# Optimization experiments

Measured on AMD Instinct MI355X. Metric: run time of the kernel, lower is better.

## Reference

```python
import math
import jax
import jax.numpy as jnp
from jax import lax

D_MODEL = 1024
BATCH = 2
SEQ = 8192
DEPTH = 4

GRID_W = 64
CTX_LEN = 256
D_MIX = D_MODEL
W_GROUP = D_MIX // 4
EPS = 1e-6
CONV_W = 3
ROPE_BASE = 10000.0

ML_HEADS = 4
ML_DH = W_GROUP // ML_HEADS
ML_CHUNK = 64

MLA_HEADS = 4
MLA_NOPE = 64
MLA_ROPE = 32
MLA_V = W_GROUP // MLA_HEADS
MLA_Q_LORA = 256
MLA_KV_LORA = 128
ATTN_BLOCK = 128

SSD_HEADDIM = 64
SSD_HEADS = W_GROUP // SSD_HEADDIM
SSD_GROUPS = 2
SSD_STATE = 128
SSD_CHUNK = 64

S5_GROUP = 16
S5_NGROUPS = W_GROUP // S5_GROUP
S5_STATE = 64

D_FF = 2816

ML_COLS = 4 * W_GROUP + 4 * ML_HEADS
MLA_COLS = MLA_Q_LORA + MLA_KV_LORA + MLA_ROPE
SSD_COLS = 2 * W_GROUP + 2 * SSD_GROUPS * SSD_STATE + 2 * SSD_HEADS
S5_COLS = W_GROUP
P_IN = ML_COLS + MLA_COLS + SSD_COLS + S5_COLS
SPLIT_IN = (ML_COLS, ML_COLS + MLA_COLS, ML_COLS + MLA_COLS + SSD_COLS)


def rmsnorm(x, g):
    x32 = x.astype(jnp.float32)
    y = x32 * lax.rsqrt(jnp.mean(x32 * x32, axis=-1, keepdims=True) + EPS)
    return (y * g.astype(jnp.float32)).astype(x.dtype)


def modulate(h, shift, scale):
    return h * (1 + scale) + shift


def dwconv(x, w, b=None):
    pad = (CONV_W - 1) // 2
    y = lax.conv_general_dilated(x, w[:, None, :].astype(x.dtype), window_strides=(1,),
                                 padding=((pad, pad),), dimension_numbers=('NWC', 'WIO', 'NWC'),
                                 feature_group_count=x.shape[-1])
    return y if b is None else y + b


def axial_rope_tables(n_tokens, dim):
    rows = n_tokens // GRID_W
    row = jnp.broadcast_to(jnp.arange(rows)[:, None], (rows, GRID_W)).reshape(-1).astype(jnp.float32)
    col = jnp.broadcast_to(jnp.arange(GRID_W)[None, :], (rows, GRID_W)).reshape(-1).astype(jnp.float32)
    n_freq = dim // 4
    inv = ROPE_BASE ** (-jnp.arange(n_freq, dtype=jnp.float32) / n_freq)
    ang = jnp.concatenate([row[:, None] * inv, col[:, None] * inv], axis=-1)
    return jnp.cos(ang), jnp.sin(ang)


def apply_rope(x, cos, sin):
    x1, x2 = jnp.split(x.astype(jnp.float32), 2, axis=-1)
    cs, sn = cos[:, None, :], sin[:, None, :]
    return jnp.concatenate([x1 * cs - x2 * sn, x1 * sn + x2 * cs], axis=-1).astype(x.dtype)


def mlstm_chunked(q, k, v, ig, lf, state):
    bsz, nh, T, dh = q.shape
    nc = T // ML_CHUNK

    def to_chunks(a):
        return jnp.moveaxis(a.reshape(a.shape[:2] + (nc, ML_CHUNK) + a.shape[3:]), 2, 0)

    mask = jnp.tril(jnp.ones((ML_CHUNK, ML_CHUNK), dtype=bool))

    def step(carry, blk):
        C, n, m = carry
        qb, kb, vb, ib, fb = blk
        b = jnp.cumsum(fb, axis=-1)
        dmat = jnp.where(mask, b[..., :, None] - b[..., None, :] + ib[..., None, :], -jnp.inf)
        inter = b + m[..., None]
        m_t = jnp.maximum(inter, jnp.max(dmat, axis=-1))
        w_inter = jnp.exp(inter - m_t)
        s = jnp.einsum('bhtd,bhsd->bhts', qb, kb) * jnp.exp(dmat - m_t[..., None])
        num = jnp.einsum('bhts,bhse->bhte', s, vb) + w_inter[..., None] * jnp.einsum('bhtd,bhde->bhte', qb, C)
        den = jnp.sum(s, axis=-1) + w_inter * jnp.einsum('bhtd,bhd->bht', qb, n)
        h = num / jnp.maximum(jnp.abs(den), jnp.exp(-m_t))[..., None]
        b_last = b[..., -1]
        w_log = b_last[..., None] - b + ib
        m_new = jnp.maximum(b_last + m, jnp.max(w_log, axis=-1))
        decay = jnp.exp(b_last + m - m_new)
        w_s = jnp.exp(w_log - m_new[..., None])
        C = decay[..., None, None] * C + jnp.einsum('bhs,bhsd,bhse->bhde', w_s, kb, vb)
        n = decay[..., None] * n + jnp.einsum('bhs,bhsd->bhd', w_s, kb)
        return (C, n, m_new), h

    state, h = lax.scan(step, state, tuple(to_chunks(a) for a in (q, k, v, ig, lf)))
    return jnp.moveaxis(h, 0, 2).reshape(bsz, nh, T, dh), state


def mlstm_mixer(pc, pl, gate_bias, norm_g):
    def prep(p):
        q, k, v, o, g = jnp.split(p, [W_GROUP, 2 * W_GROUP, 3 * W_GROUP, 4 * W_GROUP], axis=-1)
        bsz, T = p.shape[:2]

        def heads(a):
            return jnp.moveaxis(a.astype(jnp.float32).reshape(bsz, T, ML_HEADS, ML_DH), 2, 1)

        g = jnp.moveaxis(g.astype(jnp.float32).reshape(bsz, T, 4, ML_HEADS) + gate_bias, 1, 3)
        return heads(q), heads(k) * ML_DH ** -0.5, heads(v), o, g

    qc, kc, vc, oc, gc = prep(pc)
    ql, kl, vl, ol, gl = prep(pl)
    bsz = pl.shape[0]
    zero = (jnp.zeros((bsz, ML_HEADS, ML_DH, ML_DH), jnp.float32),
            jnp.zeros((bsz, ML_HEADS, ML_DH), jnp.float32),
            jnp.zeros((bsz, ML_HEADS), jnp.float32))
    flip = lambda a: jnp.flip(a, axis=2)
    hc_sum, hl_sum = 0.0, 0.0
    for d in range(2):
        ctx_args = (qc, kc, vc, gc[:, 2 * d], jax.nn.log_sigmoid(gc[:, 2 * d + 1]))
        lat_args = (ql, kl, vl, gl[:, 2 * d], jax.nn.log_sigmoid(gl[:, 2 * d + 1]))
        if d == 1:
            ctx_args = tuple(flip(a) for a in ctx_args)
            lat_args = tuple(flip(a) for a in lat_args)
        hc, st = mlstm_chunked(*ctx_args, zero)
        hl, _ = mlstm_chunked(*lat_args, st)
        if d == 1:
            hc, hl = flip(hc), flip(hl)
        hc_sum = hc_sum + hc
        hl_sum = hl_sum + hl

    def out(h, o):
        bsz_, _, T, _ = h.shape
        h = rmsnorm(jnp.moveaxis(h, 1, 2), norm_g.reshape(ML_HEADS, ML_DH)).reshape(bsz_, T, W_GROUP)
        return (h * jax.nn.sigmoid(o.astype(jnp.float32))).astype(o.dtype)

    return out(hc_sum, oc), out(hl_sum, ol)


def mla_mixer(pc, pl, q_norm, kv_norm, w_uq, w_ukv, cos, sin):
    scale = (MLA_NOPE + MLA_ROPE) ** -0.5

    def project(p, rotate):
        cq, ckv, kr = jnp.split(p, [MLA_Q_LORA, MLA_Q_LORA + MLA_KV_LORA], axis=-1)
        bsz, T = p.shape[:2]
        q = (rmsnorm(cq, q_norm) @ w_uq).reshape(bsz, T, MLA_HEADS, MLA_NOPE + MLA_ROPE)
        kv = (rmsnorm(ckv, kv_norm) @ w_ukv).reshape(bsz, T, MLA_HEADS, MLA_NOPE + MLA_V)
        q_nope, q_rope = jnp.split(q, [MLA_NOPE], axis=-1)
        k_nope, v = jnp.split(kv, [MLA_NOPE], axis=-1)
        kr = kr[:, :, None, :]
        if rotate:
            q_rope = apply_rope(q_rope, cos, sin)
            kr = apply_rope(kr, cos, sin)
        q = jnp.concatenate([q_nope, q_rope], axis=-1)
        k = jnp.concatenate([k_nope, jnp.broadcast_to(kr, k_nope.shape[:-1] + (MLA_ROPE,))], axis=-1)
        return q, k, v

    def attend(q, k, v):
        s = jnp.einsum('bqhd,bkhd->bhqk', q, k).astype(jnp.float32) * scale
        p = jax.nn.softmax(s, axis=-1).astype(v.dtype)
        return jnp.einsum('bhqk,bkhd->bqhd', p, v)

    qc, kc, vc = project(pc, False)
    ql, kl, vl = project(pl, True)
    bsz, Tc = pc.shape[:2]
    T = pl.shape[1]
    yc = attend(qc, kc, vc).reshape(bsz, Tc, W_GROUP)
    k_all = jnp.concatenate([kl, kc], axis=1)
    v_all = jnp.concatenate([vl, vc], axis=1)
    nb = T // ATTN_BLOCK
    qb = jnp.moveaxis(ql.reshape(bsz, nb, ATTN_BLOCK, MLA_HEADS, MLA_NOPE + MLA_ROPE), 1, 0)
    yl = lax.map(lambda qq: attend(qq, k_all, v_all), qb)
    yl = jnp.moveaxis(yl, 0, 1).reshape(bsz, T, W_GROUP)
    return yc, yl


def ssd_chunked(q, k, v, la, S):
    bsz, nh, T, _ = q.shape
    nc = T // SSD_CHUNK

    def to_chunks(a):
        return jnp.moveaxis(a.reshape(a.shape[:2] + (nc, SSD_CHUNK) + a.shape[3:]), 2, 0)

    mask = jnp.tril(jnp.ones((SSD_CHUNK, SSD_CHUNK), dtype=bool))

    def step(S, blk):
        qb, kb, vb, lb = blk
        cs = jnp.cumsum(lb, axis=-1)
        decay = jnp.exp(jnp.where(mask, cs[..., :, None] - cs[..., None, :], -jnp.inf))
        y = jnp.einsum('bhts,bhsp->bhtp', jnp.einsum('bhtn,bhsn->bhts', qb, kb) * decay, vb) \
            + jnp.exp(cs)[..., None] * jnp.einsum('bhtn,bhnp->bhtp', qb, S)
        w_s = jnp.exp(cs[..., -1:] - cs)
        S = jnp.exp(cs[..., -1])[..., None, None] * S + jnp.einsum('bhs,bhsn,bhsp->bhnp', w_s, kb, vb)
        return S, y

    S, y = lax.scan(step, S, tuple(to_chunks(a) for a in (q, k, v, la)))
    return jnp.moveaxis(y, 0, 2).reshape(bsz, nh, T, v.shape[-1]), S


def ssd_mixer(pc, pl, conv_w, conv_b, a_log, dt_bias, d_skip, norm_g):
    gn = SSD_GROUPS * SSD_STATE
    rep = SSD_HEADS // SSD_GROUPS

    def prep(p):
        z, xbc, dt = jnp.split(p, [W_GROUP, 2 * W_GROUP + 2 * gn], axis=-1)
        xbc = jax.nn.silu(dwconv(xbc, conv_w, conv_b)).astype(jnp.float32)
        xs, bm, cm = jnp.split(xbc, [W_GROUP, W_GROUP + gn], axis=-1)
        bsz, T = p.shape[:2]
        xs = jnp.moveaxis(xs.reshape(bsz, T, SSD_HEADS, SSD_HEADDIM), 2, 1)
        bm = jnp.repeat(jnp.moveaxis(bm.reshape(bsz, T, SSD_GROUPS, SSD_STATE), 2, 1), rep, axis=1)
        cm = jnp.repeat(jnp.moveaxis(cm.reshape(bsz, T, SSD_GROUPS, SSD_STATE), 2, 1), rep, axis=1)
        dt = jax.nn.softplus(dt.astype(jnp.float32).reshape(bsz, T, 2, SSD_HEADS) + dt_bias)
        return z, xs, bm, cm, jnp.moveaxis(dt, 1, 3)

    zc, xc, bc, cc, dtc = prep(pc)
    zl, xl, bl, cl, dtl = prep(pl)
    bsz = pl.shape[0]
    zero = jnp.zeros((bsz, SSD_HEADS, SSD_STATE, SSD_HEADDIM), jnp.float32)
    flip = lambda a: jnp.flip(a, axis=2)
    yc = d_skip[:, None, None] * xc
    yl = d_skip[:, None, None] * xl
    for d in range(2):
        A = -jnp.exp(a_log[d])[:, None]
        ctx_args = (cc, bc * dtc[:, d, ..., None], xc, dtc[:, d] * A)
        lat_args = (cl, bl * dtl[:, d, ..., None], xl, dtl[:, d] * A)
        if d == 1:
            ctx_args = tuple(flip(a) for a in ctx_args)
            lat_args = tuple(flip(a) for a in lat_args)
        hc, S = ssd_chunked(*ctx_args, zero)
        hl, _ = ssd_chunked(*lat_args, S)
        if d == 1:
            hc, hl = flip(hc), flip(hl)
        yc = yc + hc
        yl = yl + hl

    def out(y, z):
        bsz_, _, T, _ = y.shape
        y = jnp.moveaxis(y, 1, 2).reshape(bsz_, T, W_GROUP)
        return rmsnorm(y * jax.nn.silu(z.astype(jnp.float32)), norm_g).astype(z.dtype)

# ... rest of the reference not shown
```

## Files before the change

kernel.hip:

```cpp
#include <hip/hip_runtime.h>
#include <hip/hip_cooperative_groups.h>
#include <cstdio>
#include <cstdint>
namespace cg = cooperative_groups;

#ifndef PROBE_MASK
#define PROBE_MASK 63
#endif
#ifndef ZERO_FILL
#define ZERO_FILL 0
#endif
#ifndef MULTI_LAUNCH
#define MULTI_LAUNCH 0
#endif

typedef unsigned short bf16_t;
typedef short bf16x8 __attribute__((ext_vector_type(8)));
typedef float f32x4 __attribute__((ext_vector_type(4)));
typedef unsigned u32x4 __attribute__((ext_vector_type(4)));
typedef unsigned u32x2 __attribute__((ext_vector_type(2)));
#define DI __device__ __forceinline__
#define MFMA16(a, b, c) __builtin_amdgcn_mfma_f32_16x16x32_bf16((a), (b), (c), 0, 0, 0)

constexpr int NB = 2, T = 8192, TC = 256, NL = 4;
// ... 8 lines not shown
constexpr size_t SZ_WIN = (size_t)NL * 2816 * 1024 * 2, SZ_WUQ = (size_t)NL * 384 * 256 * 2, SZ_WUKV = (size_t)NL * 512 * 128 * 2,
                 SZ_WGLU = (size_t)NL * 256 * 256 * 2, SZ_WOUT = (size_t)NL * 1024 * 1024 * 2, SZ_WUP = (size_t)NL * 5632 * 1024 * 2,
                 SZ_WDN = (size_t)NL * 1024 * 2816 * 2, SZ_MOD = (size_t)NL * 3 * 6144 * 4, SZ_CTX = (size_t)512 * 1024 * 4,
                 SZ_HY = (size_t)NROW * 1024 * 2, SZ_GML = (size_t)NROW * 16 * 4, SZ_DTR = (size_t)NROW * 8 * 4, SZ_SSQ = (size_t)NROW * 4 * 4,
                 SZ_QRAW = (size_t)NROW * 384 * 2, SZ_KH = (size_t)NB * 4 * TALL * 64 * 2 + (size_t)NB * TALL * 32 * 2, SZ_VT = (size_t)NB * 4 * 64 * TALL * 2,
                 SZ_S5S = (size_t)NB * 16 * 2 * NCH * 128 * 4, SZ_MLM = (size_t)16 * NCH * 32 * 4, SZ_SSA = (size_t)16 * NCH * 32 * 4,
                 SZ_P = (size_t)NROW * PINP * 2, SZ_MLS = (size_t)16 * NCH * 4160 * 4, SZ_SSDS = (size_t)16 * NCH * 8192 * 4;
constexpr size_t OFF_WIN = 0, OFF_WUQ = OFF_WIN + SZ_WIN, OFF_WUKV = OFF_WUQ + SZ_WUQ, OFF_WGLU = OFF_WUKV + SZ_WUKV,
                 OFF_WOUT = OFF_WGLU + SZ_WGLU, OFF_WUP = OFF_WOUT + SZ_WOUT, OFF_WDN = OFF_WUP + SZ_WUP, OFF_MOD = OFF_WDN + SZ_WDN,
                 OFF_CTX = OFF_MOD + SZ_MOD, OFF_HY = OFF_CTX + SZ_CTX, OFF_GML = OFF_HY + SZ_HY, OFF_DTR = OFF_GML + SZ_GML,
                 OFF_SSQ = OFF_DTR + SZ_DTR, OFF_QRAW = OFF_SSQ + SZ_SSQ, OFF_KH = OFF_QRAW + SZ_QRAW, OFF_VT = OFF_KH + SZ_KH,
                 OFF_S5S = OFF_VT + SZ_VT, OFF_MLM = OFF_S5S + SZ_S5S, OFF_SSA = OFF_MLM + SZ_MLM,
                 OFF_R = ((OFF_SSA + SZ_SSA + 255) / 256) * 256, OFF_P = OFF_R, OFF_MLS = OFF_P + SZ_P, OFF_SSDS = OFF_MLS + SZ_MLS,
                 WS_NEED = OFF_SSDS + SZ_SSDS;
static_assert((size_t)NROW * 5632 * 2 <= SZ_P + SZ_MLS + SZ_SSDS, "UG overlay");

constexpr size_t OFF_KR = OFF_KH + (size_t)NB * 4 * TALL * 64 * 2;
struct Params {
  const float *x, *c, *ctx, *c_ctx, *w_mod, *b_mod, *norm1, *norm2, *w_in, *ml_gate_bias, *ml_norm, *mla_q_norm, *mla_kv_norm,
      *mla_w_uq, *mla_w_ukv, *ssd_conv_w, *ssd_conv_b, *ssd_a_log, *ssd_dt_bias, *ssd_d, *ssd_norm, *s5_a_re, *s5_a_im, *s5_log_dt,
      *s5_b_re, *s5_b_im, *s5_c_re, *s5_c_im, *s5_d, *s5_w_glu, *w_out, *ffn_w_up, *ffn_conv_w, *ffn_w_down, *final_norm;
  float* xb;
  char* ws;
  int ph_lo, ph_hi;
};

typedef __bf16 hbf16x2 __attribute__((ext_vector_type(2)));
typedef float f32x2 __attribute__((ext_vector_type(2)));
DI bf16_t f2bf(float x) { return __builtin_bit_cast(bf16_t, (__bf16)x); }
DI float bf2f(bf16_t v) { return __uint_as_float(((unsigned)v) << 16); }
DI unsigned pack2(float lo, float hi) { f32x2 v = {lo, hi}; return __builtin_bit_cast(unsigned, __builtin_convertvector(v, hbf16x2)); }
DI float bflo(unsigned w) { return __uint_as_float(w << 16); }
DI float bfhi(unsigned w) { return __uint_as_float(w & 0xffff0000u); }
DI float silu_f(float x) { return x / (1.f + __expf(-x)); }
DI float sigm_f(float x) { return 1.f / (1.f + __expf(-x)); }
DI float softplus_f(float x) { return fmaxf(x, 0.f) + log1pf(__expf(-fabsf(x))); }
DI float logsigm_f(float x) { return fminf(x, 0.f) - log1pf(__expf(-fabsf(x))); }
DI float gelu_tanh_f(float x) { float u = 0.7978845608f * (x + 0.044715f * x * x * x); return x * sigm_f(2.f * u); }
DI float wave_sum(float v) { for (int o = 32; o; o >>= 1) v += __shfl_xor(v, o); return v; }
DI float wave_max(float v) { for (int o = 32; o; o >>= 1) v = fmaxf(v, __shfl_xor(v, o)); return v; }
DI float wave_incl_scan(float v, int lane) { for (int o = 1; o < 64; o <<= 1) { float t = __shfl_up(v, o); if (lane >= o) v += t; } return v; }
DI float red16_max(float v) { v = fmaxf(v, __shfl_xor(v, 1)); v = fmaxf(v, __shfl_xor(v, 2)); v = fmaxf(v, __shfl_xor(v, 4)); v = fmaxf(v, __shfl_xor(v, 8)); return v; }
DI float red16_sum(float v) { v += __shfl_xor(v, 1); v += __shfl_xor(v, 2); v += __shfl_xor(v, 4); v += __shfl_xor(v, 8); return v; }
DI bf16x8 ld_frag(const bf16_t* p) { return *(const bf16x8*)p; }
DI bf16x8 mk_frag(unsigned a, unsigned b, unsigned c, unsigned d) { u32x4 u = {a, b, c, d}; return __builtin_bit_cast(bf16x8, u); }
DI bf16x8 frag_from_f32(const float* p, float sgn) {
  float4 a = *(const float4*)p, b = *(const float4*)(p + 4);
  return mk_frag(pack2(a.x * sgn, a.y * sgn), pack2(a.z * sgn, a.w * sgn), pack2(b.x * sgn, b.y * sgn), pack2(b.z * sgn, b.w * sgn));
}
DI int ltid() { int t = threadIdx.x; asm volatile("" : "+v"(t)); return t; }
DI int row_of(int b, int part, int t) { return part ? NLAT + b * TC + t : b * T + t; }

DI void tr_tile(const float* __restrict__ src, int K, int N, bf16_t* __restrict__ dst, const float* gain, int glo, int ghi, int tk, int tn, float* tile) {
  const int tid = ltid(), c = tid & 63, rq = tid >> 6;
  for (int rr = 0; rr < 16; ++rr) {
    const int r = rr * 4 + rq, k = tk * 64 + r, n = tn * 64 + c;
    float v = (n < N) ? src[(size_t)k * N + n] : 0.f;
    if (gain && k >= glo && k < ghi) v *= gain[k - glo];
    tile[r * 65 + c] = v;
  }
  __syncthreads();
  for (int cc = 0; cc < 16; ++cc) { const int n = cc * 4 + rq; dst[(size_t)(tn * 64 + n) * K + tk * 64 + c] = f2bf(tile[c * 65 + n]); }
  __syncthreads();
}

constexpr int TR_PER_LAYER = 3128, P0_TR = NL * TR_PER_LAYER, P0_MOD = NL * 96, P0_CPX = NLAT * 1024 / 4096, P0_CPC = 512 * 1024 / 4096;
constexpr int P0_ZERO = (int)((WS_NEED - OFF_HY + 65535) / 65536);
constexpr int P0_ITEMS = P0_TR + P0_MOD + P0_CPX + P0_CPC + (ZERO_FILL ? P0_ZERO : 0);

DI void p0_item(const Params& p, int item, char* smem) {
  const int tid = ltid();
  if (item < P0_TR) {
    const int l = item / TR_PER_LAYER; int t = item % TR_PER_LAYER; float* tile = (float*)smem;
    if (t < 704) { tr_tile(p.w_in + (size_t)l * 1024 * 2744, 1024, 2744, (bf16_t*)(p.ws + OFF_WIN) + (size_t)l * 2816 * 1024, nullptr, 0, 0, t / 44, t % 44, tile); return; }
    t -= 704;
    if (t < 24) { tr_tile(p.mla_w_uq + (size_t)l * 256 * 384, 256, 384, (bf16_t*)(p.ws + OFF_WUQ) + (size_t)l * 384 * 256, p.mla_q_norm + l * 256, 0, 256, t / 6, t % 6, tile); return; }
    t -= 24;
    if (t < 16) { tr_tile(p.mla_w_ukv + (size_t)l * 128 * 512, 128, 512, (bf16_t*)(p.ws + OFF_WUKV) + (size_t)l * 512 * 128, p.mla_kv_norm + l * 128, 0, 128, t / 8, t % 8, tile); return; }
    t -= 16;
    if (t < 16) { tr_tile(p.s5_w_glu + (size_t)l * 256 * 256, 256, 256, (bf16_t*)(p.ws + OFF_WGLU) + (size_t)l * 256 * 256, nullptr, 0, 0, t / 4, t % 4, tile); return; }
    t -= 16;
    if (t < 256) { tr_tile(p.w_out + (size_t)l * 1024 * 1024, 1024, 1024, (bf16_t*)(p.ws + OFF_WOUT) + (size_t)l * 1024 * 1024, p.ssd_norm + l * 256, 512, 768, t / 16, t % 16, tile); return; }
    t -= 256;
    if (t < 1408) { tr_tile(p.ffn_w_up + (size_t)l * 1024 * 5632, 1024, 5632, (bf16_t*)(p.ws + OFF_WUP) + (size_t)l * 5632 * 1024, nullptr, 0, 0, t / 88, t % 88, tile); return; }
    t -= 1408;
    tr_tile(p.ffn_w_down + (size_t)l * 2816 * 1024, 2816, 1024, (bf16_t*)(p.ws + OFF_WDN) + (size_t)l * 1024 * 2816, nullptr, 0, 0, t / 16, t % 16, tile);
    return;
  }
  item -= P0_TR;
  if (item < P0_MOD) {
    const int l = item / 96, cb = item % 96, cl = tid & 63, kq = tid >> 6;
    float* sv = (float*)smem;
    float* red = sv + 3072;
    for (int i = tid; i < 1024; i += 256) { sv[i] = silu_f(p.c[i]); sv[1024 + i] = silu_f(p.c[1024 + i]); sv[2048 + i] = silu_f(p.c_ctx[i]); }
    __syncthreads();
    const int col = cb * 64 + cl; const float* W = p.w_mod + (size_t)l * 1024 * 6144 + col;
    float a0 = 0.f, a1 = 0.f, a2 = 0.f;
#pragma unroll 8
    for (int k = kq * 256; k < kq * 256 + 256; ++k) { const float w = W[(size_t)k * 6144]; a0 += sv[k] * w; a1 += sv[1024 + k] * w; a2 += sv[2048 + k] * w; }
    red[(kq * 3 + 0) * 64 + cl] = a0; red[(kq * 3 + 1) * 64 + cl] = a1; red[(kq * 3 + 2) * 64 + cl] = a2;
    __syncthreads();
    if (tid < 192) {
      const int s = tid >> 6; const float bm = p.b_mod[l * 6144 + col];
      const float v = red[(0 * 3 + s) * 64 + cl] + red[(1 * 3 + s) * 64 + cl] + red[(2 * 3 + s) * 64 + cl] + red[(3 * 3 + s) * 64 + cl] + bm;
      ((float*)(p.ws + OFF_MOD))[(size_t)(l * 3 + s) * 6144 + col] = v;
    }
    __syncthreads();
    return;
  }
  item -= P0_MOD;
  if (item >= P0_CPX + P0_CPC) {
    item -= P0_CPX + P0_CPC;
    char* z = p.ws + OFF_HY + (size_t)item * 65536;
    const size_t lim = WS_NEED - OFF_HY - (size_t)item * 65536;
    for (int i = 0; i < 16; ++i) { const size_t o = (size_t)(i * 256 + tid) * 16; if (o < lim) *(u32x4*)(z + o) = (u32x4){0u, 0u, 0u, 0u}; }
    return;
  }
  const float* src; float* dst;
  if (item < P0_CPX) { src = p.x + (size_t)item * 4096; dst = p.xb + (size_t)item * 4096; }
  else { item -= P0_CPX; src = p.ctx + (size_t)item * 4096; dst = (float*)(p.ws + OFF_CTX) + (size_t)item * 4096; }
  for (int i = 0; i < 4; ++i) { const int o = (i * 256 + tid) * 4; *(float4*)(dst + o) = *(const float4*)(src + o); }
}

DI void norm_item(const Params& p, int l, int which, int item) {
  const int lane = ltid() & 63, w = __builtin_amdgcn_readfirstlane(ltid() >> 6), row = item * 4 + w;
  const float* x = row < NLAT ? p.xb + (size_t)row * 1024 : (const float*)(p.ws + OFF_CTX) + (size_t)(row - NLAT) * 1024;
  float4 v[4]; float ss = 0.f;
#pragma unroll
  for (int i = 0; i < 4; ++i) { v[i] = *(const float4*)(x + (i * 64 + lane) * 4); ss += v[i].x * v[i].x + v[i].y * v[i].y + v[i].z * v[i].z + v[i].w * v[i].w; }
  ss = wave_sum(ss);
  const float rstd = rsqrtf(ss * (1.f / 1024.f) + 1e-6f);
  const int s = row < NLAT ? row / T : 2;
  const float* g = (which ? p.norm2 : p.norm1) + l * 1024;
  const float* md = (const float*)(p.ws + OFF_MOD) + (size_t)(l * 3 + s) * 6144 + (which ? 3072 : 0);
  bf16_t* H = (bf16_t*)(p.ws + OFF_HY) + (size_t)row * 1024;
#pragma unroll
  for (int i = 0; i < 4; ++i) {
    const int k = (i * 64 + lane) * 4;
    const float4 g4 = *(const float4*)(g + k), sh = *(const float4*)(md + k), sc = *(const float4*)(md + 1024 + k);
    u32x2 o; o.x = pack2(v[i].x * rstd * g4.x * (1.f + sc.x) + sh.x, v[i].y * rstd * g4.y * (1.f + sc.y) + sh.y);
    o.y = pack2(v[i].z * rstd * g4.z * (1.f + sc.z) + sh.z, v[i].w * rstd * g4.w * (1.f + sc.w) + sh.w);
    *(u32x2*)(H + k) = o;
  }
}

template <int AMODE, class Epi>
DI void gemm_tile(const bf16_t* __restrict__ A, int lda, const bf16_t* __restrict__ Bt, int ldb, int K, int m0, int n0, char* smem, const float* ssq, Epi epi) {
  bf16_t* As = (bf16_t*)smem; bf16_t* Bs = As + 128 * 72;
  const int tid = ltid(), lane = tid & 63, w = __builtin_amdgcn_readfirstlane(tid >> 6), wm = w >> 1, wn = w & 1, l15 = lane & 15, g4 = lane >> 4;
  u32x4 ar[4], br[4]; float rs[4];
  const int r0 = tid >> 3, cc = tid & 7;
  const bf16_t* ap = A + (size_t)(m0 + r0) * lda + cc * 8;
  const bf16_t* bp = Bt + (size_t)(n0 + r0) * ldb + cc * 8;
  const size_t astep = (size_t)32 * lda, bstep = (size_t)32 * ldb;
  if (AMODE == 1) {
#pragma unroll
    for (int i = 0; i < 4; ++i) { const float* q = ssq + (m0 + r0 + 32 * i); rs[i] = rsqrtf((q[0] + q[NROW] + q[2 * NROW] + q[3 * NROW]) * (1.f / 256.f) + 1e-6f); }
  }
  f32x4 acc[4][4];
#pragma unroll
  for (int i = 0; i < 4; ++i)
#pragma unroll
    for (int j = 0; j < 4; ++j) acc[i][j] = (f32x4){0.f, 0.f, 0.f, 0.f};
#pragma unroll
  for (int i = 0; i < 4; ++i) { ar[i] = *(const u32x4*)(ap + i * astep); br[i] = *(const u32x4*)(bp + i * bstep); }
  const int nk = K >> 6;
  for (int kt = 0; kt < nk; ++kt) {
    if (AMODE == 1 && kt >= 8 && kt < 12) {
#pragma unroll
      for (int i = 0; i < 4; ++i) {
        const float s = rs[i]; u32x4 q = ar[i];
        q.x = pack2(bflo(q.x) * s, bfhi(q.x) * s); q.y = pack2(bflo(q.y) * s, bfhi(q.y) * s);
        q.z = pack2(bflo(q.z) * s, bfhi(q.z) * s); q.w = pack2(bflo(q.w) * s, bfhi(q.w) * s); ar[i] = q;
      }
    }
#pragma unroll
    for (int i = 0; i < 4; ++i) { *(u32x4*)(As + (r0 + 32 * i) * 72 + cc * 8) = ar[i]; *(u32x4*)(Bs + (r0 + 32 * i) * 72 + cc * 8) = br[i]; }
    __syncthreads();
    if (kt + 1 < nk) {
#pragma unroll
      for (int i = 0; i < 4; ++i) { ar[i] = *(const u32x4*)(ap + i * astep + (kt + 1) * 64); br[i] = *(const u32x4*)(bp + i * bstep + (kt + 1) * 64); }
    }
    __builtin_amdgcn_sched_barrier(0);
#pragma unroll
    for (int ks = 0; ks < 2; ++ks) {
      bf16x8 af[4], bfr[4];
#pragma unroll
      for (int i = 0; i < 4; ++i) { af[i] = ld_frag(As + (64 * wm + 16 * i + l15) * 72 + ks * 32 + g4 * 8); bfr[i] = ld_frag(Bs + (64 * wn + 16 * i + l15) * 72 + ks * 32 + g4 * 8); }
#pragma unroll
      for (int i = 0; i < 4; ++i)
#pragma unroll
        for (int j = 0; j < 4; ++j) acc[i][j] = MFMA16(bfr[j], af[i], acc[i][j]);
    }
    __syncthreads();
  }
#pragma unroll
  for (int i = 0; i < 4; ++i)
#pragma unroll
    for (int j = 0; j < 4; ++j) epi(m0 + 64 * wm + 16 * i + l15, n0 + 64 * wn + 16 * j + 4 * g4, acc[i][j]);
}

DI void store_bf4(bf16_t* dst, f32x4 v) { u32x2 o; o.x = pack2(v[0], v[1]); o.y = pack2(v[2], v[3]); *(u32x2*)dst = o; }

DI void gemm_in_item(const Params& p, int l, int item, char* smem) {
  const int mt = item / 22, nt = item % 22;
  bf16_t* P = (bf16_t*)(p.ws + OFF_P); float* GML = (float*)(p.ws + OFF_GML); float* DTR = (float*)(p.ws + OFF_DTR);
  gemm_tile<0>((const bf16_t*)(p.ws + OFF_HY), 1024, (const bf16_t*)(p.ws + OFF_WIN) + (size_t)l * 2816 * 1024, 1024, 1024, mt * 128, nt * 128, smem, nullptr,
               [&](int row, int col, f32x4 v) {
                 store_bf4(P + (size_t)row * PINP + col, v);
                 if (col >= 1024 && col < 1040) *(f32x4*)(GML + (size_t)row * 16 + (col - 1024)) = v;
                 if (col >= 2480 && col < 2488) *(f32x4*)(DTR + (size_t)row * 8 + (col - 2480)) = v;
               });
}

DI void tile_rstd(const bf16_t* P, int m0, int col0, int ncols, float* rst) {
  const int tid = ltid(), r = tid >> 1, hf = tid & 1, n = ncols >> 1;
  const bf16_t* src = P + (size_t)(m0 + r) * PINP + col0 + hf * n;
  float ss = 0.f;
  for (int c = 0; c < n; c += 8) { const u32x4 q = *(const u32x4*)(src + c);
    ss += bflo(q.x) * bflo(q.x) + bfhi(q.x) * bfhi(q.x) + bflo(q.y) * bflo(q.y) + bfhi(q.y) * bfhi(q.y) + bflo(q.z) * bflo(q.z) + bfhi(q.z) * bfhi(q.z) + bflo(q.w) * bflo(q.w) + bfhi(q.w) * bfhi(q.w); }
  ss += __shfl_xor(ss, 1);
  if (hf == 0) rst[r] = rsqrtf(ss / (float)ncols + 1e-6f);
  __syncthreads();
}
DI void qproj_item(const Params& p, int l, int item, char* smem) {
  const int mt = item / 3, nt = item % 3; const bf16_t* P = (const bf16_t*)(p.ws + OFF_P);
  float* rst = (float*)(smem + 36864);
  tile_rstd(P, mt * 128, C_CQ, 256, rst);
  bf16_t* Q = (bf16_t*)(p.ws + OFF_QRAW);
  gemm_tile<0>(P + C_CQ, PINP, (const bf16_t*)(p.ws + OFF_WUQ) + (size_t)l * 384 * 256, 256, 256, mt * 128, nt * 128, smem, nullptr,
               [&](int row, int col, f32x4 v) { const float r = rst[row - mt * 128]; store_bf4(Q + (size_t)row * 384 + col, v * r); });
  __syncthreads();
}
DI void kvproj_item(const Params& p, int l, int item, char* smem) {
  const int mt = item / 4, nt = item % 4; const bf16_t* P = (const bf16_t*)(p.ws + OFF_P);
  float* rst = (float*)(smem + 36864);
  tile_rstd(P, mt * 128, C_CKV, 128, rst);
  bf16_t* KH = (bf16_t*)(p.ws + OFF_KH); bf16_t* VT = (bf16_t*)(p.ws + OFF_VT);
  gemm_tile<0>(P + C_CKV, PINP, (const bf16_t*)(p.ws + OFF_WUKV) + (size_t)l * 512 * 128, 128, 128, mt * 128, nt * 128, smem, nullptr,
               [&](int row, int col, f32x4 v) {
                 const float r = rst[row - mt * 128]; v = v * r;
                 const int hh = col >> 7, dd = col & 127;
                 int b, tpos; if (row < NLAT) { b = row / T; tpos = row % T; } else { b = (row - NLAT) / TC; tpos = T + (row - NLAT) % TC; }
                 if (dd < 64) store_bf4(KH + ((size_t)(b * 4 + hh) * TALL + tpos) * 64 + dd, v);
                 else {
                   bf16_t* vp = VT + ((size_t)(b * 4 + hh) * 64 + (dd - 64)) * TALL + tpos;
                   vp[0] = f2bf(v[0]); vp[TALL] = f2bf(v[1]); vp[2 * TALL] = f2bf(v[2]); vp[3 * TALL] = f2bf(v[3]);
                 }
               });
  __syncthreads();
}
DI void rope_cs(int t, int i, float& cs, float& sn) {
  const int pos = (i < 8) ? (t >> 6) : (t & 63); const int f = i & 7;
  const float inv = exp2f(-(float)f * (13.287712379549449f / 8.f));
  const float ang = (float)pos * inv;
  cs = cosf(ang); sn = sinf(ang);
}
DI void ropek_item(const Params& p, int item) {
  const int row = item * 256 + ltid();
  const bf16_t* src = (const bf16_t*)(p.ws + OFF_P) + (size_t)row * PINP + C_KR;
  u32x4 q[4];
#pragma unroll
  for (int i = 0; i < 4; ++i) q[i] = *(const u32x4*)(src + i * 8);
  float v[32];
#pragma unroll
  for (int i = 0; i < 4; ++i) { v[i * 8 + 0] = bflo(q[i].x); v[i * 8 + 1] = bfhi(q[i].x); v[i * 8 + 2] = bflo(q[i].y); v[i * 8 + 3] = bfhi(q[i].y);
    v[i * 8 + 4] = bflo(q[i].z); v[i * 8 + 5] = bfhi(q[i].z); v[i * 8 + 6] = bflo(q[i].w); v[i * 8 + 7] = bfhi(q[i].w); }
  int b, tpos;
  if (row < NLAT) {
    b = row / T; tpos = row % T;
#pragma unroll
    for (int i = 0; i < 16; ++i) { float cs, sn; rope_cs(tpos, i, cs, sn); const float x1 = v[i], x2 = v[i + 16]; v[i] = x1 * cs - x2 * sn; v[i + 16] = x1 * sn + x2 * cs; }
  } else { b = (row - NLAT) / TC; tpos = T + (row - NLAT) % TC; }
  u32x4 o[4];
#pragma unroll
  for (int i = 0; i < 4; ++i) { o[i].x = pack2(v[i * 8], v[i * 8 + 1]); o[i].y = pack2(v[i * 8 + 2], v[i * 8 + 3]); o[i].z = pack2(v[i * 8 + 4], v[i * 8 + 5]); o[i].w = pack2(v[i * 8 + 6], v[i * 8 + 7]); }
  bf16_t* dst = (bf16_t*)(p.ws + OFF_KR) + ((size_t)b * TALL + tpos) * 32;
#pragma unroll
  for (int i = 0; i < 4; ++i) *(u32x4*)(dst + i * 8) = o[i];
}

DI void attn_item(const Params& p, int item, char* smem) {
  const int tid = ltid(), lane = tid & 63, w = __builtin_amdgcn_readfirstlane(tid >> 6), l15 = lane & 15, g4 = lane >> 4;
  int b, h, qt, latent;
  if (item < 512) { latent = 1; qt = item & 63; h = (item >> 6) & 3; b = item >> 8; }
  else { latent = 0; const int i2 = item - 512; qt = i2 & 1; h = (i2 >> 1) & 3; b = i2 >> 3; }
  const int qrow0 = latent ? b * T + qt * 128 : NLAT + b * TC + qt * 128;
  bf16_t* Qs = (bf16_t*)smem;
  bf16_t* Ks = (bf16_t*)smem;
  bf16_t* Vs = Ks + 64 * 104;
  const bf16_t* Qraw = (const bf16_t*)(p.ws + OFF_QRAW);
  const float qscale = 0.10206207261596577f * 1.4426950408889634f;
// ... 566 lines not shown
      for (int blk = 0; blk < 4; ++blk) {
        asm volatile("s_waitcnt lgkmcnt(0)" ::: "memory");
#pragma unroll 4
        for (int st = 0; st < 16; ++st) {
          const int step = blk * 16 + st, s = dir ? 63 - step : step;
          s5_step(q, us, s, xr, xi);
          xs[(s & 15) * 136 + lane] = f2bf(xr); xs[(s & 15) * 136 + 64 + lane] = f2bf(xi);
        }
        asm volatile("s_waitcnt lgkmcnt(0)" ::: "memory");
        f32x4 a = {0.f, 0.f, 0.f, 0.f};
#pragma unroll
        for (int ks = 0; ks < 4; ++ks) a = MFMA16(ld_frag(xs + l15 * 136 + ks * 32 + g4 * 8), cf[ks], a);
        const int ib = dir ? 3 - blk : blk;
        yt[ib] += a;
      }
    }
#pragma unroll
    for (int ib = 0; ib < 4; ++ib)
#pragma unroll
      for (int j = 0; j < 4; ++j) {
        const int tok = 16 * ib + 4 * g4 + j, ch = g * 16 + l15;
        const float u = bf2f(P[(size_t)(row0 + tok) * PINP + C_S5 + ch]);
        yg[tok * 264 + ch] = f2bf(gelu_tanh_f(yt[ib][j] + p.s5_d[l * 256 + ch] * u));
      }
  }
  __syncthreads();
  const bf16_t* Wg = (const bf16_t*)(p.ws + OFF_WGLU) + (size_t)l * 256 * 256;
  bf16_t* Y = (bf16_t*)(p.ws + OFF_HY);
#pragma unroll 1
  for (int ns = 0; ns < 4; ++ns) {
    f32x4 acc[4];
#pragma unroll
    for (int ms = 0; ms < 4; ++ms) acc[ms] = (f32x4){0.f, 0.f, 0.f, 0.f};
#pragma unroll
    for (int ks = 0; ks < 8; ++ks) {
      const bf16x8 wf = ld_frag(Wg + (size_t)(64 * w + 16 * ns + l15) * 256 + ks * 32 + g4 * 8);
#pragma unroll
      for (int ms = 0; ms < 4; ++ms) acc[ms] = MFMA16(wf, ld_frag(yg + (16 * ms + l15) * 264 + ks * 32 + g4 * 8), acc[ms]);
    }
#pragma unroll
    for (int ms = 0; ms < 4; ++ms) {
      const int tok = 16 * ms + l15, n0 = 64 * w + 16 * ns + 4 * g4;
      const u32x2 yv = *(const u32x2*)(yg + tok * 264 + n0);
      f32x4 o; o[0] = bflo(yv.x) * sigm_f(acc[ms][0]); o[1] = bfhi(yv.x) * sigm_f(acc[ms][1]); o[2] = bflo(yv.y) * sigm_f(acc[ms][2]); o[3] = bfhi(yv.y) * sigm_f(acc[ms][3]);
      store_bf4(Y + (size_t)(row0 + tok) * 1024 + 768 + n0, o);
    }
  }
  __syncthreads();
}

DI void outproj_item(const Params& p, int l, int item, char* smem) {
  const int mt = item >> 3, nt = item & 7;
  const float* MOD = (const float*)(p.ws + OFF_MOD);
  gemm_tile<1>((const bf16_t*)(p.ws + OFF_HY), 1024, (const bf16_t*)(p.ws + OFF_WOUT) + (size_t)l * 1024 * 1024, 1024, 1024, mt * 128, nt * 128, smem, (const float*)(p.ws + OFF_SSQ),
               [&](int row, int col, f32x4 v) {
                 const int s = row < NLAT ? row / T : 2;
                 const f32x4 gt = *(const f32x4*)(MOD + (size_t)(l * 3 + s) * 6144 + 2048 + col);
                 float* xp = row < NLAT ? p.xb + (size_t)row * 1024 + col : (float*)(p.ws + OFF_CTX) + (size_t)(row - NLAT) * 1024 + col;
                 *(f32x4*)xp = *(f32x4*)xp + gt * v;
               });
}
DI void ffnup_item(const Params& p, int l, int item, char* smem) {
  const int mt = item / 44, nt = item % 44;
  bf16_t* UG = (bf16_t*)(p.ws + OFF_R);
  gemm_tile<0>((const bf16_t*)(p.ws + OFF_HY), 1024, (const bf16_t*)(p.ws + OFF_WUP) + (size_t)l * 5632 * 1024, 1024, 1024, mt * 128, nt * 128, smem, nullptr,
               [&](int row, int col, f32x4 v) { store_bf4(UG + (size_t)row * 5632 + col, v); });
}
DI void act_item(const Params& p, int l, int item) {
  bf16_t* UG = (bf16_t*)(p.ws + OFF_R);
  const float* cw = p.ffn_conv_w + (size_t)l * 3 * DFF;
  for (int i = 0; i < 11; ++i) {
    const int id = ltid() + 256 * i, r = id / 352, cc = id % 352, row = item * 8 + r, k = cc * 8;
    int t, tl; if (row < NLAT) { t = row % T; tl = T; } else { t = (row - NLAT) % TC; tl = TC; }
    bf16_t* up = UG + (size_t)row * 5632 + k; const bf16_t* gp = up + DFF;
    const u32x4 z = {0u, 0u, 0u, 0u};
    const u32x4 u = *(const u32x4*)up, g0 = *(const u32x4*)gp, gm = t > 0 ? *(const u32x4*)(gp - 5632) : z, gn = t < tl - 1 ? *(const u32x4*)(gp + 5632) : z;
    const float uf[8] = {bflo(u.x), bfhi(u.x), bflo(u.y), bfhi(u.y), bflo(u.z), bfhi(u.z), bflo(u.w), bfhi(u.w)};
    const float a[8] = {bflo(gm.x), bfhi(gm.x), bflo(gm.y), bfhi(gm.y), bflo(gm.z), bfhi(gm.z), bflo(gm.w), bfhi(gm.w)};
    const float m[8] = {bflo(g0.x), bfhi(g0.x), bflo(g0.y), bfhi(g0.y), bflo(g0.z), bfhi(g0.z), bflo(g0.w), bfhi(g0.w)};
    const float n[8] = {bflo(gn.x), bfhi(gn.x), bflo(gn.y), bfhi(gn.y), bflo(gn.z), bfhi(gn.z), bflo(gn.w), bfhi(gn.w)};
    float o[8];
#pragma unroll
    for (int j = 0; j < 8; ++j) o[j] = silu_f(cw[k + j] * a[j] + cw[DFF + k + j] * m[j] + cw[2 * DFF + k + j] * n[j]) * uf[j];
    u32x4 ov; ov.x = pack2(o[0], o[1]); ov.y = pack2(o[2], o[3]); ov.z = pack2(o[4], o[5]); ov.w = pack2(o[6], o[7]);
    *(u32x4*)up = ov;
  }
}
DI void ffndown_item(const Params& p, int l, int item, char* smem) {
  const int mt = item >> 3, nt = item & 7;
  const float* MOD = (const float*)(p.ws + OFF_MOD);
  gemm_tile<0>((const bf16_t*)(p.ws + OFF_R), 5632, (const bf16_t*)(p.ws + OFF_WDN) + (size_t)l * 1024 * 2816, 2816, 2816, mt * 128, nt * 128, smem, nullptr,
               [&](int row, int col, f32x4 v) {
                 const int s = row < NLAT ? row / T : 2;
                 const f32x4 gt = *(const f32x4*)(MOD + (size_t)(l * 3 + s) * 6144 + 5120 + col);
                 float* xp = row < NLAT ? p.xb + (size_t)row * 1024 + col : (float*)(p.ws + OFF_CTX) + (size_t)(row - NLAT) * 1024 + col;
                 *(f32x4*)xp = *(f32x4*)xp + gt * v;
               });
}
DI void final_item(const Params& p, int item) {
  const int lane = ltid() & 63, w = __builtin_amdgcn_readfirstlane(ltid() >> 6), row = item * 4 + w;
  float* x = p.xb + (size_t)row * 1024;
  float4 v[4]; float ss = 0.f;
#pragma unroll
  for (int i = 0; i < 4; ++i) { v[i] = *(const float4*)(x + (i * 64 + lane) * 4); ss += v[i].x * v[i].x + v[i].y * v[i].y + v[i].z * v[i].z + v[i].w * v[i].w; }
  ss = wave_sum(ss);
  const float rstd = rsqrtf(ss * (1.f / 1024.f) + 1e-6f);
#pragma unroll
  for (int i = 0; i < 4; ++i) {
    const int k = (i * 64 + lane) * 4; const float4 g = *(const float4*)(p.final_norm + k);
    float4 o; o.x = v[i].x * rstd * g.x; o.y = v[i].y * rstd * g.y; o.z = v[i].z * rstd * g.z; o.w = v[i].w * rstd * g.w;
    *(float4*)(x + k) = o;
  }
}

constexpr int PPL = 12;
constexpr int N_PHASES = 2 + NL * PPL;
#define FOR_ITEMS(n) for (int it = blockIdx.x; it < (n); it += gridDim.x)

DI void run_phase(const Params& p, int ph, char* smem) {
  if (ph == 0) { FOR_ITEMS(P0_ITEMS) p0_item(p, it, smem); return; }
  if (ph == N_PHASES - 1) { FOR_ITEMS(NLAT / 4) final_item(p, it); return; }
  const int l = (ph - 1) / PPL, k = (ph - 1) % PPL;
  const int mtiles = (l == NL - 1) ? 128 : 132;
  switch (k) {
    case 0: FOR_ITEMS(NROW / 4) norm_item(p, l, 0, it); break;
    case 1: FOR_ITEMS(132 * 22) gemm_in_item(p, l, it, smem); break;
    case 2: FOR_ITEMS(2112) s5_p1(p, l, it, smem); break;
    case 3: {
      constexpr int n0 = 2112, n1 = n0 + 2112, n2 = n1 + 528, n3 = n2 + 396, n5 = n3 + 66;
      FOR_ITEMS(n5) {
        if (it < n0) ssd_p1(p, l, it, smem);
        else if (it < n1) mlstm_p1(p, l, it - n0, smem);
        else if (it < n2) kvproj_item(p, l, it - n1, smem);
        else if (it < n3) qproj_item(p, l, it - n2, smem);
        else ropek_item(p, it - n3);
      }
    } break;
    case 4: {
      constexpr int n0 = 512, n1 = n0 + 260, n2 = n1 + 16;
      FOR_ITEMS(n2) { if (it < n0) ssd_p2(p, it); else if (it < n1) mlstm_p2(p, it - n0); else s5_p2(p, l, it - n1); }
    } break;
    case 5: FOR_ITEMS(264) s5_p3(p, l, it, smem); break;
    case 6: {
      constexpr int n0 = 528, n2 = n0 + 1056, n3 = n2 + 1056;
// ... 143 lines not shown
```

Measured before the change: 7.433 ms.

## Vectorize weight transpose, stage GEMM epilogues via LDS, double-buffer K prefetch

The weight transpose now uses float4 loads and 16-byte packed bf16 stores through a padded LDS tile. The modulation matvec moves to the front of the phase-0 work list and its unroll goes from 8 to 16. The GEMM main loop is unrolled by two with two register sets, so global loads for tile k+2 are issued while tile k is computed. Epilogues for gemm_in and ffn_up are staged through shared memory to get coalesced 16-byte stores, and out_proj and ffn_down go through an fp32 LDS staging path. These changes aim at uncoalesced global stores and load latency, at the cost of more registers, extra barriers and extra LDS traffic.

New measurement: 7.220 ms. 1.03x faster.

```diff
diff --git a/kernel.hip b/kernel.hip
--- a/kernel.hip
+++ b/kernel.hip
@@ -84,15 +84,26 @@
 DI int row_of(int b, int part, int t) { return part ? NLAT + b * TC + t : b * T + t; }
 
 DI void tr_tile(const float* __restrict__ src, int K, int N, bf16_t* __restrict__ dst, const float* gain, int glo, int ghi, int tk, int tn, float* tile) {
-  const int tid = ltid(), c = tid & 63, rq = tid >> 6;
-  for (int rr = 0; rr < 16; ++rr) {
-    const int r = rr * 4 + rq, k = tk * 64 + r, n = tn * 64 + c;
-    float v = (n < N) ? src[(size_t)k * N + n] : 0.f;
-    if (gain && k >= glo && k < ghi) v *= gain[k - glo];
-    tile[r * 65 + c] = v;
-  }
-  __syncthreads();
-  for (int cc = 0; cc < 16; ++cc) { const int n = cc * 4 + rq; dst[(size_t)(tn * 64 + n) * K + tk * 64 + c] = f2bf(tile[c * 65 + n]); }
+  const int tid = ltid(), c4 = tid & 15, rq = tid >> 4;
+  const bool vec = (N & 3) == 0;
+#pragma unroll
+  for (int rr = 0; rr < 4; ++rr) {
+    const int r = rr * 16 + rq, k = tk * 64 + r, n = tn * 64 + c4 * 4;
+    float4 v;
+    if (vec && n + 3 < N) v = *(const float4*)(src + (size_t)k * N + n);
+    else { v.x = n < N ? src[(size_t)k * N + n] : 0.f; v.y = n + 1 < N ? src[(size_t)k * N + n + 1] : 0.f; v.z = n + 2 < N ? src[(size_t)k * N + n + 2] : 0.f; v.w = n + 3 < N ? src[(size_t)k * N + n + 3] : 0.f; }
+    if (gain && k >= glo && k < ghi) { const float g = gain[k - glo]; v.x *= g; v.y *= g; v.z *= g; v.w *= g; }
+    *(float4*)(tile + r * 68 + c4 * 4) = v;
+  }
+  __syncthreads();
+#pragma unroll
+  for (int q = 0; q < 2; ++q) {
+    const int id = tid + 256 * q, n = id >> 3, k0 = (id & 7) * 8;
+    u32x4 o;
+    o.x = pack2(tile[(k0 + 0) * 68 + n], tile[(k0 + 1) * 68 + n]); o.y = pack2(tile[(k0 + 2) * 68 + n], tile[(k0 + 3) * 68 + n]);
+    o.z = pack2(tile[(k0 + 4) * 68 + n], tile[(k0 + 5) * 68 + n]); o.w = pack2(tile[(k0 + 6) * 68 + n], tile[(k0 + 7) * 68 + n]);
+    *(u32x4*)(dst + (size_t)(tn * 64 + n) * K + tk * 64 + k0) = o;
+  }
   __syncthreads();
 }
 
@@ -102,6 +113,27 @@
 
 DI void p0_item(const Params& p, int item, char* smem) {
   const int tid = ltid();
+  if (item < P0_MOD) {
+    const int l = item / 96, cb = item % 96, cl = tid & 63, kq = tid >> 6;
+    float* sv = (float*)smem;
+    float* red = sv + 3072;
+    for (int i = tid; i < 1024; i += 256) { sv[i] = silu_f(p.c[i]); sv[1024 + i] = silu_f(p.c[1024 + i]); sv[2048 + i] = silu_f(p.c_ctx[i]); }
+    __syncthreads();
+    const int col = cb * 64 + cl; const float* W = p.w_mod + (size_t)l * 1024 * 6144 + col;
+    float a0 = 0.f, a1 = 0.f, a2 = 0.f;
+#pragma unroll 16
+    for (int k = kq * 256; k < kq * 256 + 256; ++k) { const float w = W[(size_t)k * 6144]; a0 += sv[k] * w; a1 += sv[1024 + k] * w; a2 += sv[2048 + k] * w; }
+    red[(kq * 3 + 0) * 64 + cl] = a0; red[(kq * 3 + 1) * 64 + cl] = a1; red[(kq * 3 + 2) * 64 + cl] = a2;
+    __syncthreads();
+    if (tid < 192) {
+      const int s = tid >> 6; const float bm = p.b_mod[l * 6144 + col];
+      const float v = red[(0 * 3 + s) * 64 + cl] + red[(1 * 3 + s) * 64 + cl] + red[(2 * 3 + s) * 64 + cl] + red[(3 * 3 + s) * 64 + cl] + bm;
+      ((float*)(p.ws + OFF_MOD))[(size_t)(l * 3 + s) * 6144 + col] = v;
+    }
+    __syncthreads();
+    return;
+  }
+  item -= P0_MOD;
   if (item < P0_TR) {
     const int l = item / TR_PER_LAYER; int t = item % TR_PER_LAYER; float* tile = (float*)smem;
     if (t < 704) { tr_tile(p.w_in + (size_t)l * 1024 * 2744, 1024, 2744, (bf16_t*)(p.ws + OFF_WIN) + (size_t)l * 2816 * 1024, nullptr, 0, 0, t / 44, t % 44, tile); return; }
@@ -120,27 +152,6 @@
     return;
   }
   item -= P0_TR;
-  if (item < P0_MOD) {
-    const int l = item / 96, cb = item % 96, cl = tid & 63, kq = tid >> 6;
-    float* sv = (float*)smem;
-    float* red = sv + 3072;
-    for (int i = tid; i < 1024; i += 256) { sv[i] = silu_f(p.c[i]); sv[1024 + i] = silu_f(p.c[1024 + i]); sv[2048 + i] = silu_f(p.c_ctx[i]); }
-    __syncthreads();
-    const int col = cb * 64 + cl; const float* W = p.w_mod + (size_t)l * 1024 * 6144 + col;
-    float a0 = 0.f, a1 = 0.f, a2 = 0.f;
-#pragma unroll 8
-    for (int k = kq * 256; k < kq * 256 + 256; ++k) { const float w = W[(size_t)k * 6144]; a0 += sv[k] * w; a1 += sv[1024 + k] * w; a2 += sv[2048 + k] * w; }
-    red[(kq * 3 + 0) * 64 + cl] = a0; red[(kq * 3 + 1) * 64 + cl] = a1; red[(kq * 3 + 2) * 64 + cl] = a2;
-    __syncthreads();
-    if (tid < 192) {
-      const int s = tid >> 6; const float bm = p.b_mod[l * 6144 + col];
-      const float v = red[(0 * 3 + s) * 64 + cl] + red[(1 * 3 + s) * 64 + cl] + red[(2 * 3 + s) * 64 + cl] + red[(3 * 3 + s) * 64 + cl] + bm;
-      ((float*)(p.ws + OFF_MOD))[(size_t)(l * 3 + s) * 6144 + col] = v;
-    }
-    __syncthreads();
-    return;
-  }
-  item -= P0_MOD;
   if (item >= P0_CPX + P0_CPC) {
     item -= P0_CPX + P0_CPC;
     char* z = p.ws + OFF_HY + (size_t)item * 65536;
@@ -176,11 +187,34 @@
   }
 }
 
-template <int AMODE, class Epi>
+DI u32x4 scale_bf8(u32x4 q, float s) {
+  q.x = pack2(bflo(q.x) * s, bfhi(q.x) * s); q.y = pack2(bflo(q.y) * s, bfhi(q.y) * s);
+  q.z = pack2(bflo(q.z) * s, bfhi(q.z) * s); q.w = pack2(bflo(q.w) * s, bfhi(q.w) * s); return q;
+}
+#define GEMM_STEP(AR, BR, KT)                                                                                         \
+  {                                                                                                                   \
+    if (AMODE == 1 && (KT) >= 8 && (KT) < 12) {                                                                       \
+      _Pragma("unroll") for (int i = 0; i < 4; ++i) AR[i] = scale_bf8(AR[i], rs[i]);                                  \
+    }                                                                                                                 \
+    _Pragma("unroll") for (int i = 0; i < 4; ++i) { *(u32x4*)(As + (r0 + 32 * i) * 72 + cc * 8) = AR[i]; *(u32x4*)(Bs + (r0 + 32 * i) * 72 + cc * 8) = BR[i]; } \
+    __syncthreads();                                                                                                  \
+    if ((KT) + 2 < nk) {                                                                                              \
+      _Pragma("unroll") for (int i = 0; i < 4; ++i) { AR[i] = *(const u32x4*)(ap + i * astep + ((KT) + 2) * 64); BR[i] = *(const u32x4*)(bp + i * bstep + ((KT) + 2) * 64); } \
+    }                                                                                                                 \
+    __builtin_amdgcn_sched_barrier(0);                                                                                \
+    _Pragma("unroll") for (int ks = 0; ks < 2; ++ks) {                                                                \
+      bf16x8 af[4], bfr[4];                                                                                           \
+      _Pragma("unroll") for (int i = 0; i < 4; ++i) { af[i] = ld_frag(As + (64 * wm + 16 * i + l15) * 72 + ks * 32 + g4 * 8); bfr[i] = ld_frag(Bs + (64 * wn + 16 * i + l15) * 72 + ks * 32 + g4 * 8); } \
+      _Pragma("unroll") for (int i = 0; i < 4; ++i)                                                                   \
+        _Pragma("unroll") for (int j = 0; j < 4; ++j) acc[i][j] = MFMA16(bfr[j], af[i], acc[i][j]);                   \
+    }                                                                                                                 \
+    __syncthreads();                                                                                                  \
+  }
+template <int AMODE, int STAGE, class Epi>
 DI void gemm_tile(const bf16_t* __restrict__ A, int lda, const bf16_t* __restrict__ Bt, int ldb, int K, int m0, int n0, char* smem, const float* ssq, Epi epi) {
   bf16_t* As = (bf16_t*)smem; bf16_t* Bs = As + 128 * 72;
   const int tid = ltid(), lane = tid & 63, w = __builtin_amdgcn_readfirstlane(tid >> 6), wm = w >> 1, wn = w & 1, l15 = lane & 15, g4 = lane >> 4;
-  u32x4 ar[4], br[4]; float rs[4];
+  u32x4 ar0[4], br0[4], ar1[4], br1[4]; float rs[4];
   const int r0 = tid >> 3, cc = tid & 7;
   const bf16_t* ap = A + (size_t)(m0 + r0) * lda + cc * 8;
   const bf16_t* bp = Bt + (size_t)(n0 + r0) * ldb + cc * 8;
@@ -194,37 +228,31 @@
   for (int i = 0; i < 4; ++i)
 #pragma unroll
     for (int j = 0; j < 4; ++j) acc[i][j] = (f32x4){0.f, 0.f, 0.f, 0.f};
-#pragma unroll
-  for (int i = 0; i < 4; ++i) { ar[i] = *(const u32x4*)(ap + i * astep); br[i] = *(const u32x4*)(bp + i * bstep); }
   const int nk = K >> 6;
-  for (int kt = 0; kt < nk; ++kt) {
-    if (AMODE == 1 && kt >= 8 && kt < 12) {
-#pragma unroll
-      for (int i = 0; i < 4; ++i) {
-        const float s = rs[i]; u32x4 q = ar[i];
-        q.x = pack2(bflo(q.x) * s, bfhi(q.x) * s); q.y = pack2(bflo(q.y) * s, bfhi(q.y) * s);
-        q.z = pack2(bflo(q.z) * s, bfhi(q.z) * s); q.w = pack2(bflo(q.w) * s, bfhi(q.w) * s); ar[i] = q;
+#pragma unroll
+  for (int i = 0; i < 4; ++i) { ar0[i] = *(const u32x4*)(ap + i * astep); br0[i] = *(const u32x4*)(bp + i * bstep); }
+#pragma unroll
+  for (int i = 0; i < 4; ++i) { ar1[i] = *(const u32x4*)(ap + i * astep + 64); br1[i] = *(const u32x4*)(bp + i * bstep + 64); }
+  for (int kt = 0; kt < nk; kt += 2) {
+    GEMM_STEP(ar0, br0, kt)
+    GEMM_STEP(ar1, br1, kt + 1)
+  }
+  if (STAGE == 2) {
+    float* Tf = (float*)smem;
+#pragma unroll
+    for (int h = 0; h < 2; ++h) {
+      if (wm == h) {
+#pragma unroll
+        for (int i = 0; i < 4; ++i)
+#pragma unroll
+          for (int j = 0; j < 4; ++j) *(f32x4*)(Tf + (16 * i + l15) * 132 + 64 * wn + 16 * j + 4 * g4) = acc[i][j];
       }
-    }
-#pragma unroll
-    for (int i = 0; i < 4; ++i) { *(u32x4*)(As + (r0 + 32 * i) * 72 + cc * 8) = ar[i]; *(u32x4*)(Bs + (r0 + 32 * i) * 72 + cc * 8) = br[i]; }
-    __syncthreads();
-    if (kt + 1 < nk) {
-#pragma unroll
-      for (int i = 0; i < 4; ++i) { ar[i] = *(const u32x4*)(ap + i * astep + (kt + 1) * 64); br[i] = *(const u32x4*)(bp + i * bstep + (kt + 1) * 64); }
-    }
-    __builtin_amdgcn_sched_barrier(0);
-#pragma unroll
-    for (int ks = 0; ks < 2; ++ks) {
-      bf16x8 af[4], bfr[4];
-#pragma unroll
-      for (int i = 0; i < 4; ++i) { af[i] = ld_frag(As + (64 * wm + 16 * i + l15) * 72 + ks * 32 + g4 * 8); bfr[i] = ld_frag(Bs + (64 * wn + 16 * i + l15) * 72 + ks * 32 + g4 * 8); }
-#pragma unroll
-      for (int i = 0; i < 4; ++i)
-#pragma unroll
-        for (int j = 0; j < 4; ++j) acc[i][j] = MFMA16(bfr[j], af[i], acc[i][j]);
-    }
-    __syncthreads();
+      __syncthreads();
+#pragma unroll
+      for (int q = 0; q < 8; ++q) { const int id = tid + 256 * q, r = id >> 5, c = id & 31; epi(m0 + 64 * h + r, n0 + c * 4, *(const f32x4*)(Tf + r * 132 + c * 4)); }
+      __syncthreads();
+    }
+    return;
   }
 #pragma unroll
   for (int i = 0; i < 4; ++i)
@@ -237,12 +265,19 @@
 DI void gemm_in_item(const Params& p, int l, int item, char* smem) {
   const int mt = item / 22, nt = item % 22;
   bf16_t* P = (bf16_t*)(p.ws + OFF_P); float* GML = (float*)(p.ws + OFF_GML); float* DTR = (float*)(p.ws + OFF_DTR);
-  gemm_tile<0>((const bf16_t*)(p.ws + OFF_HY), 1024, (const bf16_t*)(p.ws + OFF_WIN) + (size_t)l * 2816 * 1024, 1024, 1024, mt * 128, nt * 128, smem, nullptr,
+  bf16_t* Ts = (bf16_t*)smem;
+  const int m0 = mt * 128, n0 = nt * 128;
+  gemm_tile<0, 0>((const bf16_t*)(p.ws + OFF_HY), 1024, (const bf16_t*)(p.ws + OFF_WIN) + (size_t)l * 2816 * 1024, 1024, 1024, mt * 128, nt * 128, smem, nullptr,
                [&](int row, int col, f32x4 v) {
-                 store_bf4(P + (size_t)row * PINP + col, v);
+                 store_bf4(Ts + (row - m0) * 136 + (col - n0), v);
                  if (col >= 1024 && col < 1040) *(f32x4*)(GML + (size_t)row * 16 + (col - 1024)) = v;
                  if (col >= 2480 && col < 2488) *(f32x4*)(DTR + (size_t)row * 8 + (col - 2480)) = v;
                });
+  __syncthreads();
+  { const int tid = ltid();
+#pragma unroll
+    for (int i = 0; i < 8; ++i) { const int id = tid + 256 * i, r = id >> 4, c = id & 15; *(u32x4*)(P + (size_t)(m0 + r) * PINP + n0 + c * 8) = *(const u32x4*)(Ts + r * 136 + c * 8); } }
+  __syncthreads();
 }
 
 DI void tile_rstd(const bf16_t* P, int m0, int col0, int ncols, float* rst) {
@@ -260,7 +295,7 @@
   float* rst = (float*)(smem + 36864);
   tile_rstd(P, mt * 128, C_CQ, 256, rst);
   bf16_t* Q = (bf16_t*)(p.ws + OFF_QRAW);
-  gemm_tile<0>(P + C_CQ, PINP, (const bf16_t*)(p.ws + OFF_WUQ) + (size_t)l * 384 * 256, 256, 256, mt * 128, nt * 128, smem, nullptr,
+  gemm_tile<0, 0>(P + C_CQ, PINP, (const bf16_t*)(p.ws + OFF_WUQ) + (size_t)l * 384 * 256, 256, 256, mt * 128, nt * 128, smem, nullptr,
                [&](int row, int col, f32x4 v) { const float r = rst[row - mt * 128]; store_bf4(Q + (size_t)row * 384 + col, v * r); });
   __syncthreads();
 }
@@ -269,7 +304,7 @@
   float* rst = (float*)(smem + 36864);
   tile_rstd(P, mt * 128, C_CKV, 128, rst);
   bf16_t* KH = (bf16_t*)(p.ws + OFF_KH); bf16_t* VT = (bf16_t*)(p.ws + OFF_VT);
-  gemm_tile<0>(P + C_CKV, PINP, (const bf16_t*)(p.ws + OFF_WUKV) + (size_t)l * 512 * 128, 128, 128, mt * 128, nt * 128, smem, nullptr,
+  gemm_tile<0, 0>(P + C_CKV, PINP, (const bf16_t*)(p.ws + OFF_WUKV) + (size_t)l * 512 * 128, 128, 128, mt * 128, nt * 128, smem, nullptr,
                [&](int row, int col, f32x4 v) {
                  const float r = rst[row - mt * 128]; v = v * r;
                  const int hh = col >> 7, dd = col & 127;
@@ -942,7 +977,7 @@
 DI void outproj_item(const Params& p, int l, int item, char* smem) {
   const int mt = item >> 3, nt = item & 7;
   const float* MOD = (const float*)(p.ws + OFF_MOD);
-  gemm_tile<1>((const bf16_t*)(p.ws + OFF_HY), 1024, (const bf16_t*)(p.ws + OFF_WOUT) + (size_t)l * 1024 * 1024, 1024, 1024, mt * 128, nt * 128, smem, (const float*)(p.ws + OFF_SSQ),
+  gemm_tile<1, 2>((const bf16_t*)(p.ws + OFF_HY), 1024, (const bf16_t*)(p.ws + OFF_WOUT) + (size_t)l * 1024 * 1024, 1024, 1024, mt * 128, nt * 128, smem, (const float*)(p.ws + OFF_SSQ),
                [&](int row, int col, f32x4 v) {
                  const int s = row < NLAT ? row / T : 2;
                  const f32x4 gt = *(const f32x4*)(MOD + (size_t)(l * 3 + s) * 6144 + 2048 + col);
@@ -953,8 +988,15 @@
 DI void ffnup_item(const Params& p, int l, int item, char* smem) {
   const int mt = item / 44, nt = item % 44;
   bf16_t* UG = (bf16_t*)(p.ws + OFF_R);
-  gemm_tile<0>((const bf16_t*)(p.ws + OFF_HY), 1024, (const bf16_t*)(p.ws + OFF_WUP) + (size_t)l * 5632 * 1024, 1024, 1024, mt * 128, nt * 128, smem, nullptr,
-               [&](int row, int col, f32x4 v) { store_bf4(UG + (size_t)row * 5632 + col, v); });
+  bf16_t* Ts = (bf16_t*)smem;
+  const int m0 = mt * 128, n0 = nt * 128;
+  gemm_tile<0, 0>((const bf16_t*)(p.ws + OFF_HY), 1024, (const bf16_t*)(p.ws + OFF_WUP) + (size_t)l * 5632 * 1024, 1024, 1024, mt * 128, nt * 128, smem, nullptr,
+               [&](int row, int col, f32x4 v) { store_bf4(Ts + (row - m0) * 136 + (col - n0), v); });
+  __syncthreads();
+  { const int tid = ltid();
+#pragma unroll
+    for (int i = 0; i < 8; ++i) { const int id = tid + 256 * i, r = id >> 4, c = id & 15; *(u32x4*)(UG + (size_t)(m0 + r) * 5632 + n0 + c * 8) = *(const u32x4*)(Ts + r * 136 + c * 8); } }
+  __syncthreads();
 }
 DI void act_item(const Params& p, int l, int item) {
   bf16_t* UG = (bf16_t*)(p.ws + OFF_R);
@@ -979,7 +1021,7 @@
 DI void ffndown_item(const Params& p, int l, int item, char* smem) {
   const int mt = item >> 3, nt = item & 7;
   const float* MOD = (const float*)(p.ws + OFF_MOD);
-  gemm_tile<0>((const bf16_t*)(p.ws + OFF_R), 5632, (const bf16_t*)(p.ws + OFF_WDN) + (size_t)l * 1024 * 2816, 2816, 2816, mt * 128, nt * 128, smem, nullptr,
+  gemm_tile<0, 2>((const bf16_t*)(p.ws + OFF_R), 5632, (const bf16_t*)(p.ws + OFF_WDN) + (size_t)l * 1024 * 2816, 2816, 2816, mt * 128, nt * 128, smem, nullptr,
                [&](int row, int col, f32x4 v) {
                  const int s = row < NLAT ? row / T : 2;
                  const f32x4 gt = *(const f32x4*)(MOD + (size_t)(l * 3 + s) * 6144 + 5120 + col);
```
